# Optimization experiments

Hardware: AMD Instinct MI355X
Metric: run time of the kernel (lower is better)

Reference implementation:

```python
import math
import jax, jax.numpy as jnp
from jax import lax

D_MODEL = 1024
BATCH = 8
SEQ = 4096
DEPTH = 4

CHUNK = 64
Q_BLOCK = 128
D_FF = 2816
NORM_EPS = 1e-6

A_HEADS = 4
A_QK_DIM = 64
A_V_DIM = 2 * A_QK_DIM
A_WIDTH = A_HEADS * A_V_DIM
A_COLS = 3 * A_WIDTH

B_HEAD_DIM = 64
B_WIDTH = D_MODEL - A_WIDTH
B_HEADS = B_WIDTH // B_HEAD_DIM
B_DECAY_RANK = 64
B_A_RANK = 64
B_GATE_RANK = 128
B_VRES_RANK = 32
B_LN_EPS = 64e-5
B_COLS = 3 * B_WIDTH + B_DECAY_RANK + B_A_RANK + B_GATE_RANK
B_SPLITS = [B_WIDTH, 2 * B_WIDTH, 3 * B_WIDTH, 3 * B_WIDTH + B_DECAY_RANK,
            3 * B_WIDTH + B_DECAY_RANK + B_A_RANK]
EVEN_IN = A_COLS + B_COLS

C_HEADS = 4
C_QK_DIM = D_MODEL // C_HEADS
C_V_DIM = 2 * C_QK_DIM
C_QK_WIDTH = C_HEADS * C_QK_DIM
C_V_WIDTH = C_HEADS * C_V_DIM
ODD_IN = 2 * C_QK_WIDTH + 2 * C_V_WIDTH

N_EVEN = (DEPTH + 1) // 2
N_ODD = DEPTH // 2


def rms_norm(x, g, eps=NORM_EPS):
    xf = x.astype(jnp.float32)
    y = xf * lax.rsqrt(jnp.mean(xf * xf, axis=-1, keepdims=True) + eps)
    return (y * g.astype(jnp.float32)).astype(x.dtype)


def swiglu(x, w_gu, w_d):
    gate, up = jnp.split(x @ w_gu, 2, axis=-1)
    return (jax.nn.silu(gate) * up) @ w_d


def token_shift(z, mu):
    z_prev = jnp.pad(z, ((0, 0), (1, 0), (0, 0)))[:, :-1]
    return z + (z_prev - z) * mu


def diff_attention(q, k, v, lam):
    S_ = q.shape[1]
    q = q * (A_QK_DIM ** -0.5)
    slopes = 2.0 ** (-8.0 / A_HEADS * jnp.arange(1, A_HEADS + 1, dtype=jnp.float32))
    pos = jnp.arange(S_)
    chunk_id = pos // CHUNK
    outs = []
    for s0 in range(0, S_, Q_BLOCK):
        kend = s0 + Q_BLOCK
        scores = jnp.einsum('bqhmd,bkhmd->bhmqk', q[:, s0:kend], k[:, :kend]).astype(jnp.float32)
        dist = jnp.abs(pos[s0:kend][:, None] - pos[:kend][None, :]).astype(jnp.float32)
        bias = -slopes[:, None, None, None] * dist
        allowed = chunk_id[:kend][None, :] <= chunk_id[s0:kend][:, None]
        scores = jnp.where(allowed, scores + bias, -jnp.inf)
        p = jax.nn.softmax(scores, axis=-1)
        p = p[:, :, 0] - lam * p[:, :, 1]
        outs.append(jnp.einsum('bhqk,bkhe->bqhe', p.astype(v.dtype), v[:, :kend]))
    return jnp.concatenate(outs, axis=1)


def rwkv7_recurrence(r, w, k, v, kk, a):
    Bn, _, H, N = r.shape

    def step(state, inp):
        r_t, w_t, k_t, v_t, kk_t, a_t = inp
        sa = jnp.einsum('bhvk,bhk->bhv', state, -kk_t)
        state = (state * w_t[:, :, None, :]
                 + sa[..., None] * (kk_t * a_t)[:, :, None, :]
                 + v_t[..., None] * k_t[:, :, None, :])
        return state, jnp.einsum('bhvk,bhk->bhv', state, r_t)

    xs = tuple(jnp.moveaxis(t, 1, 0) for t in (r, w, k, v, kk, a))
    state0 = jnp.zeros((Bn, H, N, N), jnp.float32)
    _, y = lax.scan(step, state0, xs)
    return jnp.moveaxis(y, 0, 1)


def head_group_norm(y, w, b):
    Bn, S_ = y.shape[:2]
    mean = jnp.mean(y, axis=-1, keepdims=True)
    var = jnp.mean(jnp.square(y - mean), axis=-1, keepdims=True)
    yn = (y - mean) * lax.rsqrt(var + B_LN_EPS)
    return yn.reshape(Bn, S_, -1) * w + b


def rwkv7_time_mix(zb, mu, vec, w_up, a_up, g_up, v_first, vres):
    Bn, S_, _ = zb.shape
    f32 = jnp.float32
    zs = token_shift(zb.astype(f32), mu.astype(f32))
    r, k, v, xw, xa, xg = jnp.split(zs, B_SPLITS, axis=-1)
    w0, a0, k_k, k_a, r_k, ln_w, ln_b = vec.astype(f32)
    w = -jax.nn.softplus(-(w0 + jnp.tanh(xw) @ w_up.astype(f32))) - 0.5
    decay = jnp.exp(-jnp.exp(w))
    if vres is not None:
        v0, v_down, v_up = vres
        v = v + (v_first - v) * jax.nn.sigmoid(v0.astype(f32) + (v @ v_down.astype(f32)) @ v_up.astype(f32))
    a = jax.nn.sigmoid(a0 + xa @ a_up.astype(f32))
    g = jax.nn.sigmoid(xg) @ g_up.astype(f32)
    heads = lambda t: t.reshape(Bn, S_, B_HEADS, B_HEAD_DIM)
    kk = heads(k * k_k)
    kk = kk / jnp.maximum(jnp.sqrt(jnp.sum(kk * kk, axis=-1, keepdims=True)), 1e-12)
    k = k * (1.0 + (a - 1.0) * k_a)
    rh, kh, vh = heads(r), heads(k), heads(v)
    y = rwkv7_recurrence(rh, heads(decay), kh, vh, kk, heads(a))
    y = head_group_norm(y, ln_w, ln_b)
    r_k_h = r_k.reshape(B_HEADS, B_HEAD_DIM)
    bonus = jnp.sum(rh * kh * r_k_h, axis=-1, keepdims=True) * vh
    y = y + bonus.reshape(Bn, S_, B_WIDTH)
    return y * g, v


def diff_rwkv_mixer(h, w_in, w_out, lam_vecs, subln, lam_init, mu, vec, w_up, a_up, g_up, v_first, vres):
    Bn, S_, _ = h.shape
    z = h @ w_in
    za, zb = z[..., :A_COLS], z[..., A_COLS:]
    qa, ka, va = jnp.split(za, 3, axis=-1)
    qa = qa.reshape(Bn, S_, A_HEADS, 2, A_QK_DIM)
    ka = ka.reshape(Bn, S_, A_HEADS, 2, A_QK_DIM)
    va = va.reshape(Bn, S_, A_HEADS, A_V_DIM)
    lv = lam_vecs.astype(jnp.float32)
    lam = jnp.exp(jnp.sum(lv[0] * lv[1])) - jnp.exp(jnp.sum(lv[2] * lv[3])) + lam_init
    oa = diff_attention(qa, ka, va, lam)
    oa = rms_norm(oa, subln) * (1.0 - lam_init)
    ob, v_b = rwkv7_time_mix(zb, mu, vec, w_up, a_up, g_up, v_first, vres)
    mix = jnp.concatenate([oa.reshape(Bn, S_, A_WIDTH), ob.astype(h.dtype)], axis=-1)
    return mix @ w_out, v_b


def retention(q, k, v):
    Bn, S_, H, _ = q.shape
    dk, dv = q.shape[-1], v.shape[-1]
    n_chunks = S_ // CHUNK
    log_g = jnp.log(1.0 - 2.0 ** (-5.0 - jnp.arange(H, dtype=jnp.float32)))
    idx = jnp.arange(CHUNK, dtype=jnp.float32)
    intra = jnp.exp(log_g[:, None, None] * jnp.abs(idx[:, None] - idx[None, :]))
    q_decay = jnp.exp(log_g[:, None] * (idx + 1.0))
    k_decay = jnp.exp(log_g[:, None] * (CHUNK - 1.0 - idx))
    chunk_decay = jnp.exp(log_g * CHUNK)

    def to_chunks(t):
        return t.reshape(Bn, n_chunks, CHUNK, H, t.shape[-1]).transpose(1, 0, 3, 2, 4)

    def step(state, inp):
        qc, kc, vc = inp
        scores = jnp.einsum('bhid,bhjd->bhij', qc, kc) * intra
        y = (jnp.einsum('bhij,bhjv->bhiv', scores, vc)
             + jnp.einsum('bhid,bhdv->bhiv', qc, state) * q_decay[:, :, None])
        state = (state * chunk_decay[:, None, None]
                 + jnp.einsum('bhjd,bhjv->bhdv', kc * k_decay[:, :, None], vc))
        return state, y

    state0 = jnp.zeros((Bn, H, dk, dv), jnp.float32)
    _, y = lax.scan(step, state0, (to_chunks(q), to_chunks(k), to_chunks(v)))
    return y.transpose(1, 0, 3, 2, 4).reshape(Bn, S_, H, dv)


def retention_mixer(h, w_in, w_out):
    Bn, S_, _ = h.shape
    z = (h @ w_in).astype(jnp.float32)
    q, k, v, g = jnp.split(z, [C_QK_WIDTH, 2 * C_QK_WIDTH, 2 * C_QK_WIDTH + C_V_WIDTH], axis=-1)
    q = q.reshape(Bn, S_, C_HEADS, C_QK_DIM)
    k = k.reshape(Bn, S_, C_HEADS, C_QK_DIM) * (C_QK_DIM ** -0.5)
    v = v.reshape(Bn, S_, C_HEADS, C_V_DIM)
    y = retention(q, k, v)
    y = y * lax.rsqrt(jnp.mean(y * y, axis=-1, keepdims=True) + NORM_EPS)
    y = jax.nn.silu(g) * y.reshape(Bn, S_, C_V_WIDTH)
    return y.astype(h.dtype) @ w_out


def setup_inputs(seed: int = 0) -> dict:
    key = jax.random.key(seed)
    ks = jax.random.split(key, 24)
    nrm = lambda k, shape, s: s * jax.random.normal(k, shape, jnp.float32)
    x = nrm(ks[0], (BATCH, SEQ, D_MODEL), 1.0)
    norms = 1.0 + nrm(ks[1], (DEPTH, 6, D_MODEL), 0.05)
    ffn_wgu = nrm(ks[2], (DEPTH, 2, D_MODEL, 2 * D_FF), D_MODEL ** -0.5)
    ffn_wd = nrm(ks[3], (DEPTH, 2, D_FF, D_MODEL), D_FF ** -0.5)
    even_w_in = nrm(ks[4], (N_EVEN, D_MODEL, EVEN_IN), D_MODEL ** -0.5)
    even_w_out = nrm(ks[5], (N_EVEN, D_MODEL, D_MODEL), D_MODEL ** -0.5)
    diff_lam = nrm(ks[6], (N_EVEN, 4, A_QK_DIM), 0.1)
    diff_subln = 1.0 + nrm(ks[7], (N_EVEN, A_V_DIM), 0.05)
    rwkv_mu = jax.random.uniform(ks[8], (N_EVEN, B_COLS), jnp.float32)
    vshape = (N_EVEN, B_WIDTH)
    w0 = jnp.linspace(-6.0, -1.0, B_WIDTH, dtype=jnp.float32)[None, :] + nrm(ks[9], vshape, 0.1)
    a0 = nrm(ks[10], vshape, 0.1)
    k_k = 0.85 + nrm(ks[11], vshape, 0.05)
    k_a = 1.0 + nrm(ks[12], vshape, 0.05)
    r_k = nrm(ks[13], vshape, 0.1)
    ln_w = 1.0 + nrm(ks[14], vshape, 0.05)
    ln_b = nrm(ks[15], vshape, 0.02)
    rwkv_vec = jnp.stack([w0, a0, k_k, k_a, r_k, ln_w, ln_b], axis=1)
    rwkv_w_up = nrm(ks[16], (N_EVEN, B_DECAY_RANK, B_WIDTH), 0.1 * B_DECAY_RANK ** -0.5)
    rwkv_a_up = nrm(ks[17], (N_EVEN, B_A_RANK, B_WIDTH), 0.5 * B_A_RANK ** -0.5)
    rwkv_g_up = nrm(ks[18], (N_EVEN, B_GATE_RANK, B_WIDTH), B_GATE_RANK ** -0.5)
    rwkv_v0 = nrm(ks[19], (N_EVEN - 1, B_WIDTH), 0.1)
    rwkv_v_down = nrm(ks[20], (N_EVEN - 1, B_WIDTH, B_VRES_RANK), B_WIDTH ** -0.5)
    rwkv_v_up = nrm(ks[21], (N_EVEN - 1, B_VRES_RANK, B_WIDTH), 0.5 * B_VRES_RANK ** -0.5)
    odd_w_in = nrm(ks[22], (N_ODD, D_MODEL, ODD_IN), D_MODEL ** -0.5)
    odd_w_out = nrm(ks[23], (N_ODD, C_V_WIDTH, D_MODEL), C_V_WIDTH ** -0.5)
    return {'x': x, 'norms': norms, 'ffn_wgu': ffn_wgu, 'ffn_wd': ffn_wd,
            'even_w_in': even_w_in, 'even_w_out': even_w_out,
            'diff_lam': diff_lam, 'diff_subln': diff_subln,
            'rwkv_mu': rwkv_mu, 'rwkv_vec': rwkv_vec,
            'rwkv_w_up': rwkv_w_up, 'rwkv_a_up': rwkv_a_up, 'rwkv_g_up': rwkv_g_up,
            'rwkv_v0': rwkv_v0, 'rwkv_v_down': rwkv_v_down, 'rwkv_v_up': rwkv_v_up,
# ... rest of the reference not shown
```

## Files before the change

kernel.hip:

```cpp
#include <hip/hip_runtime.h>
#include <hip/hip_cooperative_groups.h>
#include <cstdio>
#include <cstdint>
namespace cg = cooperative_groups;

#define LAS __attribute__((address_space(3)))
#define DI __device__ __forceinline__
typedef unsigned short bf16_t;
typedef short bf16x8 __attribute__((ext_vector_type(8)));
typedef short s16x4 __attribute__((ext_vector_type(4)));
typedef float f32x4 __attribute__((ext_vector_type(4)));
typedef float f32x2 __attribute__((ext_vector_type(2)));
typedef unsigned u32x4 __attribute__((ext_vector_type(4)));
typedef unsigned u32x2 __attribute__((ext_vector_type(2)));
typedef __bf16 bf16x2_t __attribute__((ext_vector_type(2)));

#ifndef MK_PER_PHASE
#define MK_PER_PHASE 0
#endif

constexpr int M_TOK = 32768, SEQ = 4096, DM = 1024, DFF = 2816, NWAVES = 8, NTHR = 512;
constexpr int EVEN_IN = 3328, ODD_IN = 6144;
constexpr float NORM_EPS = 1e-6f;
constexpr float LOG2E = 1.4426950408889634f;

constexpr size_t MiB = 1u << 20;
constexpr size_t WS_CTL = 0, CTL_BYTES = 4096;
constexpr size_t WS_RINV = 1 * MiB;
constexpr size_t WS_WGU0 = 2 * MiB, WS_WD0 = 13 * MiB, WS_WIN = 19 * MiB, WS_WOUT = 31 * MiB, WS_WGU1 = 35 * MiB, WS_WD1 = 46 * MiB;
constexpr size_t WS_VFIRST = 52 * MiB;
constexpr size_t WS_TMP = 84 * MiB;
constexpr size_t WS_XB = WS_TMP, WS_F = WS_TMP + 64 * MiB;
constexpr size_t WS_BIG = 212 * MiB;
constexpr size_t WS_H = WS_BIG, WS_ZODD = WS_BIG, WS_MIXE = WS_BIG + 112 * MiB, WS_ZEVEN = WS_BIG + 176 * MiB;
constexpr size_t WS_RW = WS_TMP;
constexpr size_t RW_STRIDE = (size_t)M_TOK * 512;
constexpr size_t WS_YB = WS_TMP;
constexpr size_t WS_END = 596 * MiB;

constexpr int LDS_MAIN = 131072, LDS_BYTES = LDS_MAIN + 256;

DI float bf2f(unsigned short b) { return __uint_as_float((unsigned)b << 16); }
DI unsigned cvtpk(float lo, float hi) { f32x2 v = {lo, hi}; bf16x2_t b = __builtin_convertvector(v, bf16x2_t); return __builtin_bit_cast(unsigned, b); }
DI bf16_t f2bf(float f) { return (bf16_t)(cvtpk(f, 0.f) & 0xffffu); }
DI float wave_sum(float v) {
#pragma unroll
  for (int o = 1; o < 64; o <<= 1) v += __shfl_xor(v, o);
  return v;
}
DI float sigmoidf_(float x) { return __builtin_amdgcn_rcpf(1.f + __builtin_amdgcn_exp2f(-x * LOG2E)); }
DI float siluf_(float x) { return x * sigmoidf_(x); }
DI float tanhf_(float x) { return 2.f * sigmoidf_(2.f * x) - 1.f; }
// ... 181 lines not shown
  if (mode == 1) d0 = (n0 < DFF) ? 256 * (n0 / 128) + (n0 % 128) : 256 * ((n0 - DFF) / 128) + 128 + ((n0 - DFF) % 128);
  const int c = lane & 7;
#pragma unroll
  for (int j = 0; j < 4; ++j) { const int n = (lane >> 3) + 8 * j; const LAS float* s = scr + (8 * c) * 33 + n;
    u32x4 o; o.x = cvtpk(s[0 * 33], s[1 * 33]); o.y = cvtpk(s[2 * 33], s[3 * 33]); o.z = cvtpk(s[4 * 33], s[5 * 33]); o.w = cvtpk(s[6 * 33], s[7 * 33]);
    *(u32x4*)(WT + (size_t)(d0 + n) * K + k0 + 8 * c) = o; }
  asm volatile("s_waitcnt lgkmcnt(0)" ::: "memory");
}

DI void convert_layer(const Ctx& c, const Args& a, int L) {
  LAS float* scr = (LAS float*)(c.lds + c.wave * 16384);
  const int gw = c.bid * NWAVES + c.wave, NGW = c.G * NWAVES;
  const bool even = (L & 1) == 0; const int j = L >> 1;
  const float* norms = a.in[c.z + IN_NORMS] + (size_t)L * 6 * DM;
  const float* wgu0 = a.in[c.z + IN_WGU] + (size_t)(L * 2 + 0) * DM * 2 * DFF; const float* wgu1 = a.in[c.z + IN_WGU] + (size_t)(L * 2 + 1) * DM * 2 * DFF;
  const float* wd0 = a.in[c.z + IN_WD] + (size_t)(L * 2 + 0) * DFF * DM; const float* wd1 = a.in[c.z + IN_WD] + (size_t)(L * 2 + 1) * DFF * DM;
  const float* win = even ? a.in[c.z + IN_EWIN] + (size_t)j * DM * EVEN_IN : a.in[c.z + IN_OWIN] + (size_t)j * DM * ODD_IN;
  const float* wout = even ? a.in[c.z + IN_EWOUT] + (size_t)j * DM * DM : a.in[c.z + IN_OWOUT] + (size_t)j * 2048 * DM;
  const int NIN = even ? EVEN_IN : ODD_IN, KOUT = even ? DM : 2048;
  const int I_GU = (DM / 64) * (2 * DFF / 32), I_D = (DFF / 64) * (DM / 32), I_IN = (DM / 64) * (NIN / 32), I_OUT = (KOUT / 64) * (DM / 32);
  const int NIT = 2 * I_GU + 2 * I_D + I_IN + I_OUT;
  bf16_t* WGU0 = (bf16_t*)(c.ws + WS_WGU0); bf16_t* WGU1 = (bf16_t*)(c.ws + WS_WGU1); bf16_t* WD0 = (bf16_t*)(c.ws + WS_WD0); bf16_t* WD1 = (bf16_t*)(c.ws + WS_WD1);
  bf16_t* WIN = (bf16_t*)(c.ws + WS_WIN); bf16_t* WOUT = (bf16_t*)(c.ws + WS_WOUT);
  for (int it = gw; it < NIT; it += NGW) {
    int r = it;
    if (r < I_GU) { transpose_item(wgu0, DM, 2 * DFF, WGU0, 1, norms + 0 * DM, 0, 0, 1.f, scr, r, c.lane); continue; } r -= I_GU;
    if (r < I_GU) { transpose_item(wgu1, DM, 2 * DFF, WGU1, 1, norms + 4 * DM, 0, 0, 1.f, scr, r, c.lane); continue; } r -= I_GU;
    if (r < I_D) { transpose_item(wd0, DFF, DM, WD0, 0, nullptr, 0, 0, 1.f, scr, r, c.lane); continue; } r -= I_D;
    if (r < I_D) { transpose_item(wd1, DFF, DM, WD1, 0, nullptr, 0, 0, 1.f, scr, r, c.lane); continue; } r -= I_D;
    if (r < I_IN) { transpose_item(win, DM, NIN, WIN, 0, norms + 2 * DM, even ? 0 : 1024, even ? 0 : 2048, 0.0625f, scr, r, c.lane); continue; } r -= I_IN;
    transpose_item(wout, KOUT, DM, WOUT, 0, nullptr, 0, 0, 1.f, scr, r, c.lane);
  }
}

DI void rowpass(const Ctx& c, const float* xin, const bf16_t* F, const float* gain, float coef) {
  const int gw = c.bid * NWAVES + c.wave, NGW = c.G * NWAVES;
  bf16_t* XB = (bf16_t*)(c.ws + WS_XB); float* RINV = (float*)(c.ws + WS_RINV);
  f32x4 gv[4];
  if (F) {
#pragma unroll
    for (int j = 0; j < 4; ++j) gv[j] = *(const f32x4*)(gain + 256 * j + 4 * c.lane);
  }
  for (int row = gw; row < M_TOK; row += NGW) {
    const f32x4* xr = (const f32x4*)(xin + (size_t)row * DM) + c.lane;
    f32x4 v[4];
#pragma unroll
// ... 1 lines not shown
    if (F) {
      const u32x2* fr = (const u32x2*)(F + (size_t)row * DM) + c.lane;
      f32x4 f[4]; float ss = 0.f;
#pragma unroll
      for (int j = 0; j < 4; ++j) { const u32x2 w = fr[64 * j];
        f[j] = (f32x4){__uint_as_float(w.x << 16), __uint_as_float(w.x & 0xffff0000u), __uint_as_float(w.y << 16), __uint_as_float(w.y & 0xffff0000u)};
        ss += (f[j].x * f[j].x + f[j].y * f[j].y) + (f[j].z * f[j].z + f[j].w * f[j].w); }
      const float r = coef * __builtin_amdgcn_rsqf(wave_sum(ss) * (1.f / DM) + NORM_EPS);
#pragma unroll
      for (int j = 0; j < 4; ++j) v[j] = v[j] + f[j] * gv[j] * r;
    }
    float s2 = 0.f;
#pragma unroll
    for (int j = 0; j < 4; ++j) s2 += (v[j].x * v[j].x + v[j].y * v[j].y) + (v[j].z * v[j].z + v[j].w * v[j].w);
    s2 = wave_sum(s2);
    f32x4* xo = (f32x4*)(c.out + (size_t)row * DM) + c.lane;
    u32x2* xb = (u32x2*)(XB + (size_t)row * DM) + c.lane;
#pragma unroll
    for (int j = 0; j < 4; ++j) { xo[64 * j] = v[j]; u32x2 w; w.x = cvtpk(v[j].x, v[j].y); w.y = cvtpk(v[j].z, v[j].w); xb[64 * j] = w; }
    if (c.lane == 0) RINV[row] = __builtin_amdgcn_rsqf(s2 * (1.f / DM) + NORM_EPS);
  }
}

DI void rwkv_prep(const Ctx& c, const Args& a, int j) {
  const bf16_t* Z = (const bf16_t*)(c.ws + WS_ZEVEN);
  bf16_t* RW = (bf16_t*)(c.ws + WS_RW);
  bf16_t* VF = (bf16_t*)(c.ws + WS_VFIRST);
  const float* mu = a.in[c.z + IN_MU] + (size_t)j * 1792;
  const float* vec = a.in[c.z + IN_VEC] + (size_t)j * 7 * 512;
  const float* w_up = a.in[c.z + IN_WUP] + (size_t)j * 64 * 512;
  const float* a_up = a.in[c.z + IN_AUP] + (size_t)j * 64 * 512;
  const float* g_up = a.in[c.z + IN_GUP] + (size_t)j * 128 * 512;
  const bool vres = j > 0;
  const float* v0p = a.in[c.z + IN_V0] + (size_t)(j > 0 ? j - 1 : 0) * 512;
  const float* v_down = a.in[c.z + IN_VDOWN] + (size_t)(j > 0 ? j - 1 : 0) * 512 * 32;
  const float* v_up = a.in[c.z + IN_VUP] + (size_t)(j > 0 ? j - 1 : 0) * 32 * 512;
  LAS float* xs = (LAS float*)(c.lds);
  LAS float* vt = (LAS float*)(c.lds + 32768);
  LAS float* ut = (LAS float*)(c.lds + 98304);
  const int tid = c.tid, col = tid;
  const float mu_r = mu[col], mu_k = mu[512 + col], mu_v = mu[1024 + col];
  const float w0 = vec[col], a0 = vec[512 + col], k_k = vec[1024 + col], k_a = vec[1536 + col];
  for (int u = c.bid; u < M_TOK / 32; u += c.G) {
    const int t0 = u * 32; const bool first = (t0 % SEQ) == 0;
    __syncthreads();
    {
      const int cc = tid & 255, tg = tid >> 8; const float m = mu[1536 + cc];
      const int tb = t0 + tg * 16;
      float prev = (first && tg == 0) ? 0.f : bf2f(Z[(size_t)(tb - 1) * EVEN_IN + 3072 + cc]);
#pragma unroll 4
      for (int i = 0; i < 16; ++i) { const float cur = bf2f(Z[(size_t)(tb + i) * EVEN_IN + 3072 + cc]); const float zs = cur + (prev - cur) * m; prev = cur;
        const float val = cc < 64 ? tanhf_(zs) : (cc < 128 ? zs : sigmoidf_(zs)); xs[(tg * 16 + i) * 256 + cc] = val; }
    }
    __syncthreads();
#pragma unroll 1
    for (int hf = 0; hf < 2; ++hf) {
      float aw[16], aa[16], ag[16];
#pragma unroll
      for (int t = 0; t < 16; ++t) { aw[t] = 0.f; aa[t] = 0.f; ag[t] = 0.f; }
      const LAS float* xh = xs + hf * 16 * 256;
#pragma unroll 1
      for (int k = 0; k < 64; k += 4) {
        float ww[4], au[4];
#pragma unroll
        for (int e = 0; e < 4; ++e) { ww[e] = w_up[(size_t)(k + e) * 512 + col]; au[e] = a_up[(size_t)(k + e) * 512 + col]; }
#pragma unroll
        for (int t = 0; t < 16; ++t) { const f32x4 x1 = *(const LAS f32x4*)(xh + t * 256 + k); const f32x4 x2 = *(const LAS f32x4*)(xh + t * 256 + 64 + k);
          aw[t] += x1.x * ww[0] + x1.y * ww[1] + x1.z * ww[2] + x1.w * ww[3]; aa[t] += x2.x * au[0] + x2.y * au[1] + x2.z * au[2] + x2.w * au[3]; }
      }
#pragma unroll 1
      for (int k = 0; k < 128; k += 4) {
        float gg[4];
#pragma unroll
        for (int e = 0; e < 4; ++e) gg[e] = g_up[(size_t)(k + e) * 512 + col];
#pragma unroll
        for (int t = 0; t < 16; ++t) { const f32x4 x1 = *(const LAS f32x4*)(xh + t * 256 + 128 + k);
          ag[t] += x1.x * gg[0] + x1.y * gg[1] + x1.z * gg[2] + x1.w * gg[3]; }
      }
      const int tb = t0 + hf * 16;
      float pr, pk, pv;
      if (first && hf == 0) { pr = 0.f; pk = 0.f; pv = 0.f; }
      else { const bf16_t* zp = Z + (size_t)(tb - 1) * EVEN_IN + 1536 + col; pr = bf2f(zp[0]); pk = bf2f(zp[512]); pv = bf2f(zp[1024]); }
#pragma unroll
      for (int t = 0; t < 16; ++t) {
        const bf16_t* zp = Z + (size_t)(tb + t) * EVEN_IN + 1536 + col;
        const float cr = bf2f(zp[0]), ck = bf2f(zp[512]), cv = bf2f(zp[1024]);
        const float rr = cr + (pr - cr) * mu_r, kr = ck + (pk - ck) * mu_k, vv = cv + (pv - cv) * mu_v; pr = cr; pk = ck; pv = cv;
        const float ew = 0.60653065971f * sigmoidf_(w0 + aw[t]);
        const float av = sigmoidf_(a0 + aa[t]);
        const float kkr = kr * k_k; const float ss = wave_sum(kkr * kkr);
        const float kk = kkr / fmaxf(sqrtf(ss), 1e-12f);
        const float kmod = kr * (1.f + (av - 1.f) * k_a);
        const size_t o = (size_t)(tb + t) * 512 + col;
        RW[0 * RW_STRIDE + o] = f2bf(ew); RW[1 * RW_STRIDE + o] = f2bf(kk); RW[2 * RW_STRIDE + o] = f2bf(kk * av);
        RW[3 * RW_STRIDE + o] = f2bf(kmod); RW[4 * RW_STRIDE + o] = f2bf(rr); RW[6 * RW_STRIDE + o] = f2bf(ag[t]);
        if (!vres) { const bf16_t vb = f2bf(vv); RW[5 * RW_STRIDE + o] = vb; VF[o] = vb; }
        else vt[(hf * 16 + t) * 512 + col] = vv;
      }
    }
    if (vres) {
      __syncthreads();
      { const int t = tid >> 4, m2 = tid & 15; float u0 = 0.f, u1 = 0.f; const LAS float* vr = vt + t * 512;
#pragma unroll 4
        for (int q = 0; q < 512; ++q) { const float x = vr[q]; u0 += x * v_down[q * 32 + m2]; u1 += x * v_down[q * 32 + m2 + 16]; }
        ut[t * 32 + m2] = u0; ut[t * 32 + m2 + 16] = u1; }
      __syncthreads();
      float vu[32];
#pragma unroll
      for (int m = 0; m < 32; ++m) vu[m] = v_up[(size_t)m * 512 + col];
      const float v0c = v0p[col];
#pragma unroll 2
      for (int t = 0; t < 32; ++t) { float s = v0c;
#pragma unroll
        for (int m = 0; m < 32; ++m) s += ut[t * 32 + m] * vu[m];
        const float vv = vt[t * 512 + col]; const size_t o = (size_t)(t0 + t) * 512 + col; const float vf = bf2f(VF[o]);
        RW[5 * RW_STRIDE + o] = f2bf(vv + (vf - vv) * sigmoidf_(s)); }
    }
  }
}

DI void rwkv_scan_item(const Ctx& c, int item) {
  const int bh = item >> 1, half = item & 1, b = bh >> 3, h = bh & 7;
  const bf16_t* RW = (const bf16_t*)(c.ws + WS_RW);
  bf16_t* MIX = (bf16_t*)(c.ws + WS_MIXE);
  const int tid = c.tid, lane = c.lane, rg = lane >> 4, c4 = lane & 15, row = c.wave * 4 + rg;
  constexpr int BUF_F = 32 * 320 + 32 * 32;
  LAS float* buf0 = (LAS float*)c.lds;
  LAS float* ybuf = (LAS float*)c.lds + 2 * BUF_F;
  const size_t tokbase = (size_t)b * SEQ;
  const int i2 = tid & 255;
  const int l_step = i2 >> 3, l_c8 = i2 & 7, l_arr = tid >> 8;
  const bf16_t* src01 = RW + (size_t)l_arr * RW_STRIDE + (tokbase + l_step) * 512 + h * 64 + l_c8 * 8;
  const int vid = tid - 256;
  const bf16_t* srcv = RW + 5 * RW_STRIDE + (tokbase + ((vid >> 2) & 31)) * 512 + h * 64 + half * 32 + (vid & 3) * 8;
  bf16x8 p0, p1, p2;
  auto issue = [&](int ch) {
    const size_t off = (size_t)ch * 32 * 512;
    p0 = *(const bf16x8*)(src01 + off); p1 = *(const bf16x8*)(src01 + 2 * RW_STRIDE + off);
    if (tid < 256) p2 = *(const bf16x8*)(src01 + 4 * RW_STRIDE + off);
// ... 126 lines not shown
        }
    }
    if (has_next) stash((kt + 1) & 1);
    __syncthreads();
  }
  float inv[2];
#pragma unroll
  for (int m = 0; m < 2; ++m) { float l = lrun[m]; l += __shfl_xor(l, 16); l += __shfl_xor(l, 32); inv[m] = 1.f / l; }
  const float i1 = lam * inv[1];
  float ss = 0.f;
#pragma unroll
  for (int d = 0; d < 8; ++d)
#pragma unroll
    for (int e = 0; e < 4; ++e) { const float v = o[0][d][e] * inv[0] - o[1][d][e] * i1; o[0][d][e] = v; ss += v * v; }
  ss += __shfl_xor(ss, 16); ss += __shfl_xor(ss, 32);
  const float rn = __builtin_amdgcn_rsqf(ss * (1.f / 128.f) + NORM_EPS) * (1.f - lam_init);
  bf16_t* orow = MIX + (size_t)(q0 + l15) * 1024 + h * 128 + 4 * quad;
#pragma unroll
  for (int d = 0; d < 8; ++d) { const f32x4 g = *(const f32x4*)(subln + 16 * d + 4 * quad);
    u32x2 w; w.x = cvtpk(o[0][d][0] * rn * g.x, o[0][d][1] * rn * g.y); w.y = cvtpk(o[0][d][2] * rn * g.z, o[0][d][3] * rn * g.w);
    *(u32x2*)(orow + 16 * d) = w; }
}

DI void even_mixer(const Ctx& c, const Args& a, int j, int layer, unsigned* counter) {
  const float* lv = a.in[c.z + IN_LAM] + (size_t)j * 4 * 64;
  const float lam_init = 0.8f - 0.6f * __expf(-0.3f * (float)layer);
  const float d1 = wave_sum(lv[c.lane] * lv[64 + c.lane]), d2 = wave_sum(lv[128 + c.lane] * lv[192 + c.lane]);
  const float lam = __expf(d1) - __expf(d2) + lam_init;
  LAS int* qw = (LAS int*)(c.lds + LDS_MAIN + 64);
  constexpr int N_SCAN = 128, N_ATT = 8 * 4 * 32;
  for (;;) {
    __syncthreads();
    if (c.tid == 0) *qw = (int)atomicAdd(counter, 1u);
    __syncthreads();
    const int item = *qw;
    if (item >= N_SCAN + N_ATT) break;
#ifndef SKIP_SCAN
    if (item < N_SCAN) rwkv_scan_item(c, item);
    else
#endif
#ifndef SKIP_ATT
 { const int r = item - N_SCAN; const int c2 = 31 - (r >> 5), bh = r & 31; attn_unit(c, a, j, bh >> 2, bh & 3, c2, lam, lam_init); }
#endif
 ;
  }
}

DI void rwkv_post(const Ctx& c, const Args& a, int j) {
  const bf16_t* RW = (const bf16_t*)(c.ws + WS_RW);
  bf16_t* MIX = (bf16_t*)(c.ws + WS_MIXE);
  const float* vec = a.in[c.z + IN_VEC] + (size_t)j * 7 * 512;
  const int gw = c.bid * NWAVES + c.wave, NGW = c.G * NWAVES;
  for (int p = gw; p < M_TOK * 8; p += NGW) {
    const int t = p >> 3, h = p & 7, cc = h * 64 + c.lane; const size_t o = (size_t)t * 512 + cc;
    const float y = bf2f(MIX[(size_t)t * 1024 + 512 + cc]);
    const float r = bf2f(RW[4 * RW_STRIDE + o]), k = bf2f(RW[3 * RW_STRIDE + o]), v = bf2f(RW[5 * RW_STRIDE + o]), g = bf2f(RW[6 * RW_STRIDE + o]);
    const float mean = wave_sum(y) * (1.f / 64.f), d = y - mean, var = wave_sum(d * d) * (1.f / 64.f);
    const float yn = d * __builtin_amdgcn_rsqf(var + 64e-5f) * vec[5 * 512 + cc] + vec[6 * 512 + cc];
    const float bonus = wave_sum(r * k * vec[4 * 512 + cc]) * v;
    MIX[(size_t)t * 1024 + 512 + cc] = f2bf((yn + bonus) * g);
  }
}

DI void retention_unit(const Ctx& c, int bh, int slice) {
  const int b = bh >> 2, h = bh & 3;
  const bf16_t* Z = (const bf16_t*)(c.ws + WS_ZODD) + (size_t)b * SEQ * ODD_IN;
  bf16_t* YB = (bf16_t*)(c.ws + WS_YB) + (size_t)b * SEQ * 2048 + h * 512 + slice * 64;
// ... 96 lines not shown
    const bf16x8 y8 = *(const bf16x8*)(YB + (size_t)t * 2048 + h * 512 + c.lane * 8);
    bf16_t* gp = Z + (size_t)t * ODD_IN + 4096 + h * 512 + c.lane * 8;
    const bf16x8 g8 = *(const bf16x8*)gp;
    float y[8], g[8]; unpack8(y8, y); unpack8(g8, g);
    float ss = 0.f;
#pragma unroll
    for (int e = 0; e < 8; ++e) ss += y[e] * y[e];
    const float rn = __builtin_amdgcn_rsqf(wave_sum(ss) * (1.f / 512.f) + NORM_EPS);
#pragma unroll
    for (int e = 0; e < 8; ++e) y[e] = siluf_(g[e]) * y[e] * rn;
    u32x4 w; w.x = cvtpk(y[0], y[1]); w.y = cvtpk(y[2], y[3]); w.z = cvtpk(y[4], y[5]); w.w = cvtpk(y[6], y[7]);
    *(u32x4*)gp = w;
  }
}

enum { T_CONV = 0, T_GU_A, T_DOWN_A, T_ROW1, T_WIN, T_PREP, T_MIX, T_POST, T_WOUT, T_ROW3, T_GU_B, T_DOWN_B, T_RET, T_RETPOST, T_FINAL };
__global__ void __launch_bounds__(NTHR, 2) fwd_megakernel(Args args) {
  extern __shared__ __attribute__((aligned(16))) unsigned char lds_raw[];
  cg::grid_group grid = cg::this_grid();
  const int lo = args.ph_lo, hi = args.ph_hi;
#pragma unroll 1
  for (int ph = lo; ph < hi; ++ph) {
    Ctx c;
    { int tid = threadIdx.x, bid = blockIdx.x, G = gridDim.x, z = 0; unsigned char* ws = args.ws; float* out = args.out;
      asm volatile("" : "+v"(tid)); asm volatile("" : "+s"(bid), "+s"(G), "+s"(z)); asm volatile("" : "+s"(ws), "+s"(out));
      c.lds = (LAS unsigned char*)lds_raw; c.tid = tid; c.lane = tid & 63; c.wave = __builtin_amdgcn_readfirstlane(tid >> 6);
      c.G = G; c.bid = bid; c.z = z; c.ws = ws; c.out = out; }
    int L, k;
    if (ph < 12) { L = 0; k = ph; } else if (ph < 23) { L = 1; k = ph - 12; } else if (ph < 35) { L = 2; k = ph - 23; } else if (ph < 46) { L = 3; k = ph - 35; } else { L = 4; k = 0; }
    int type;
    if (L == 4) type = T_FINAL;
    else if ((L & 1) == 0) type = k;
    else type = (k <= 4) ? k : (k == 5 ? T_RET : (k == 6 ? T_RETPOST : k + 1));
    const bool even = (L & 1) == 0; const int j = L >> 1;
    const bool is_gemm = (type == T_GU_A || type == T_DOWN_A || type == T_WIN || type == T_WOUT || type == T_GU_B || type == T_DOWN_B);
    if (is_gemm) {
      pg8::Gemm g; pg8::EpiRT E;
      bf16_t* XB = (bf16_t*)(c.ws + WS_XB); bf16_t* F = (bf16_t*)(c.ws + WS_F); bf16_t* H = (bf16_t*)(c.ws + WS_H);
      const float* RINV = (const float*)(c.ws + WS_RINV);
      g.M = M_TOK;
      if (type == T_GU_A || type == T_GU_B) { g.A = XB; g.Bt = (const bf16_t*)(c.ws + (type == T_GU_A ? WS_WGU0 : WS_WGU1)); g.N = 2 * DFF; g.K = DM; g.lda = DM; g.ldb = DM; E.mode = 2; E.O = H; E.ldc = DFF; E.rs = RINV; }
      else if (type == T_DOWN_A || type == T_DOWN_B) { g.A = H; g.Bt = (const bf16_t*)(c.ws + (type == T_DOWN_A ? WS_WD0 : WS_WD1)); g.N = DM; g.K = DFF; g.lda = DFF; g.ldb = DFF; E.mode = 0; E.O = F; E.ldc = DM; E.rs = RINV; }
      else if (type == T_WIN) { const int NIN = even ? EVEN_IN : ODD_IN; g.A = XB; g.Bt = (const bf16_t*)(c.ws + WS_WIN); g.N = NIN; g.K = DM; g.lda = DM; g.ldb = DM; E.mode = 1; E.O = (bf16_t*)(c.ws + (even ? WS_ZEVEN : WS_ZODD)); E.ldc = NIN; E.rs = RINV; }
      else { if (even) { g.A = (const bf16_t*)(c.ws + WS_MIXE); g.K = DM; g.lda = DM; g.ldb = DM; } else { g.A = (const bf16_t*)(c.ws + WS_ZODD) + 4096; g.K = 2048; g.lda = ODD_IN; g.ldb = 2048; }
        g.Bt = (const bf16_t*)(c.ws + WS_WOUT); g.N = DM; E.mode = 0; E.O = F; E.ldc = DM; E.rs = RINV; }
      pg8::StaticOrder S; S.init(M_TOK, g.N, c.G, c.bid);
#ifndef SKIP_GEMM
      pg8::gemm_phase(c.lds, g, S, E);
#endif
    } else if (type == T_CONV || type == T_ROW1 || type == T_ROW3 || type == T_FINAL) {
      const float* xin = c.out; const bf16_t* F = (const bf16_t*)(c.ws + WS_F); const float* gain = nullptr; float coef = 0.5f;
      if (type == T_CONV) {
#ifndef SKIP_CONV
        convert_layer(c, args, L);
#endif
        if (L == 0) { xin = args.in[c.z + IN_X]; F = nullptr; } else gain = args.in[c.z + IN_NORMS] + (size_t)(L - 1) * 6 * DM + 5 * DM;
      } else if (type == T_ROW1) gain = args.in[c.z + IN_NORMS] + (size_t)L * 6 * DM + 1 * DM;
      else if (type == T_ROW3) { gain = args.in[c.z + IN_NORMS] + (size_t)L * 6 * DM + 3 * DM; coef = 1.0f; }
      else gain = args.in[c.z + IN_NORMS] + (size_t)3 * 6 * DM + 5 * DM;
#ifndef SKIP_ROW
      rowpass(c, xin, F, gain, coef);
#endif
    } else if (type == T_PREP) {
#ifndef SKIP_PREP
      rwkv_prep(c, args, j);
#endif
    } else if (type == T_MIX) {
#ifndef SKIP_MIX
      even_mixer(c, args, j, L, (unsigned*)(c.ws + WS_CTL) + 64 * j);
#endif
    } else if (type == T_POST) {
#ifndef SKIP_POST
      rwkv_post(c, args, j);
#endif
    } else if (type == T_RET) {
#ifndef SKIP_RET
      for (int u = c.bid; u < 256; u += c.G) retention_unit(c, u >> 3, u & 7);
#endif
    } else if (type == T_RETPOST) {
#ifndef SKIP_RETPOST
      retention_post(c);
#endif
    }
    if (ph + 1 < hi) grid.sync();
  }
}
constexpr int N_PHASES = 12 + 11 + 12 + 11 + 1;

extern "C" void kernel_launch(void* const* d_in, const int* in_sizes, int n_in, void* d_out, int out_size, void* d_ws, size_t ws_size, hipStream_t stream) {
  static int grid = 0;
  if (grid == 0) {
    if (n_in != 18 || out_size != M_TOK * DM || ws_size < WS_END) { fprintf(stderr, "kernel_launch: unexpected shapes (n_in %d, out %d, ws %zu, need %zu)\n", n_in, out_size, ws_size, (size_t)WS_END); grid = -1; return; }
    int dev = 0, cus = 0, per_cu = 0;
    hipGetDevice(&dev); hipDeviceGetAttribute(&cus, hipDeviceAttributeMultiprocessorCount, dev);
    if (hipFuncSetAttribute((const void*)fwd_megakernel, hipFuncAttributeMaxDynamicSharedMemorySize, LDS_BYTES) != hipSuccess) { fprintf(stderr, "kernel_launch: hipFuncSetAttribute failed\n"); grid = -1; return; }
    if (hipOccupancyMaxActiveBlocksPerMultiprocessor(&per_cu, (const void*)fwd_megakernel, NTHR, LDS_BYTES) != hipSuccess || per_cu < 1) { fprintf(stderr, "kernel_launch: occupancy query gives %d\n", per_cu); per_cu = 1; }
    (void)hipGetLastError();
    grid = cus * per_cu;
    if (grid > 256) grid = 256;
  }
  if (grid < 0) return;
  hipMemsetAsync((char*)d_ws + WS_CTL, 0, CTL_BYTES, stream);
  Args a{};
  for (int i = 0; i < 18; ++i) a.in[i] = (const float*)d_in[i];
  a.out = (float*)d_out; a.ws = (unsigned char*)d_ws;
// ... 10 lines not shown
```

Baseline: 11.44 ms.

## Move RWKV LoRA projections to MFMA and shard mixer work queues by XCD

The RWKV prep LoRA projections (decay, a, gate, v-residual down/up) change from scalar FP32 dot products to bf16 MFMA tiles. The LoRA weights are pre-transposed to bf16 in the workspace during the conversion phase, and the LDS staging buffers drop from float to bf16. The even-layer mixer work queue is split into eight per-XCD counters keyed by block id modulo 8, and retention units are remapped the same way, to improve L2 locality on the chiplet layout. Debug DUP_MASK duplication hooks replace the SKIP macros; they are off by default. Bf16 rounding of the LoRA inputs and weights adds approximation error, and the per-XCD queues can leave load imbalanced across chiplets.

```diff
diff --git a/kernel.hip b/kernel.hip
--- a/kernel.hip
+++ b/kernel.hip
@@ -15,6 +15,9 @@
 typedef unsigned u32x2 __attribute__((ext_vector_type(2)));
 typedef __bf16 bf16x2_t __attribute__((ext_vector_type(2)));
 
+#ifndef DUP_MASK
+#define DUP_MASK 0
+#endif
 #ifndef MK_PER_PHASE
 #define MK_PER_PHASE 0
 #endif
@@ -28,6 +31,7 @@
 constexpr size_t WS_CTL = 0, CTL_BYTES = 4096;
 constexpr size_t WS_RINV = 1 * MiB;
 constexpr size_t WS_WGU0 = 2 * MiB, WS_WD0 = 13 * MiB, WS_WIN = 19 * MiB, WS_WOUT = 31 * MiB, WS_WGU1 = 35 * MiB, WS_WD1 = 46 * MiB;
+constexpr size_t WS_LORA = 51 * MiB + 512 * 1024;
 constexpr size_t WS_VFIRST = 52 * MiB;
 constexpr size_t WS_TMP = 84 * MiB;
 constexpr size_t WS_XB = WS_TMP, WS_F = WS_TMP + 64 * MiB;
@@ -255,6 +259,20 @@
   const int NIT = 2 * I_GU + 2 * I_D + I_IN + I_OUT;
   bf16_t* WGU0 = (bf16_t*)(c.ws + WS_WGU0); bf16_t* WGU1 = (bf16_t*)(c.ws + WS_WGU1); bf16_t* WD0 = (bf16_t*)(c.ws + WS_WD0); bf16_t* WD1 = (bf16_t*)(c.ws + WS_WD1);
   bf16_t* WIN = (bf16_t*)(c.ws + WS_WIN); bf16_t* WOUT = (bf16_t*)(c.ws + WS_WOUT);
+  if (even) {
+    bf16_t* WUPT = (bf16_t*)(c.ws + WS_LORA); bf16_t* AUPT = WUPT + 512 * 64; bf16_t* GUPT = AUPT + 512 * 64; bf16_t* VDT = GUPT + 512 * 128; bf16_t* VUPT = VDT + 32 * 512;
+    const float* w_up = a.in[c.z + IN_WUP] + (size_t)j * 64 * 512; const float* a_up = a.in[c.z + IN_AUP] + (size_t)j * 64 * 512; const float* g_up = a.in[c.z + IN_GUP] + (size_t)j * 128 * 512;
+    const int NS = 16 + 16 + 32 + (j > 0 ? 8 : 0);
+    for (int it = gw; it < NS; it += NGW) {
+      int r = it;
+      if (r < 16) { transpose_item(w_up, 64, 512, WUPT, 0, nullptr, 0, 0, 1.f, scr, r, c.lane); continue; } r -= 16;
+      if (r < 16) { transpose_item(a_up, 64, 512, AUPT, 0, nullptr, 0, 0, 1.f, scr, r, c.lane); continue; } r -= 16;
+      if (r < 32) { transpose_item(g_up, 128, 512, GUPT, 0, nullptr, 0, 0, 1.f, scr, r, c.lane); continue; } r -= 32;
+      transpose_item(a.in[c.z + IN_VDOWN] + (size_t)(j - 1) * 512 * 32, 512, 32, VDT, 0, nullptr, 0, 0, 1.f, scr, r, c.lane);
+    }
+    if (j > 0) { const float* v_up = a.in[c.z + IN_VUP] + (size_t)(j - 1) * 32 * 512;
+      for (int e = c.bid * NTHR + c.tid; e < 32 * 512; e += c.G * NTHR) { const int n = e >> 5, k = e & 31; VUPT[e] = f2bf(v_up[(size_t)k * 512 + n]); } }
+  }
   for (int it = gw; it < NIT; it += NGW) {
     int r = it;
     if (r < I_GU) { transpose_item(wgu0, DM, 2 * DFF, WGU0, 1, norms + 0 * DM, 0, 0, 1.f, scr, r, c.lane); continue; } r -= I_GU;
@@ -302,25 +320,21 @@
   }
 }
 
+DI f32x4 ld_bf4(const bf16_t* p) { const u32x2 w = *(const u32x2*)p; return (f32x4){__uint_as_float(w.x << 16), __uint_as_float(w.x & 0xffff0000u), __uint_as_float(w.y << 16), __uint_as_float(w.y & 0xffff0000u)}; }
+DI void st_bf4(bf16_t* p, f32x4 v) { u32x2 w; w.x = cvtpk(v.x, v.y); w.y = cvtpk(v.z, v.w); *(u32x2*)p = w; }
 DI void rwkv_prep(const Ctx& c, const Args& a, int j) {
   const bf16_t* Z = (const bf16_t*)(c.ws + WS_ZEVEN);
   bf16_t* RW = (bf16_t*)(c.ws + WS_RW);
   bf16_t* VF = (bf16_t*)(c.ws + WS_VFIRST);
+  const bf16_t* WUPT = (const bf16_t*)(c.ws + WS_LORA); const bf16_t* AUPT = WUPT + 512 * 64; const bf16_t* GUPT = AUPT + 512 * 64;
+  const bf16_t* VDT = GUPT + 512 * 128; const bf16_t* VUPT = VDT + 32 * 512;
   const float* mu = a.in[c.z + IN_MU] + (size_t)j * 1792;
   const float* vec = a.in[c.z + IN_VEC] + (size_t)j * 7 * 512;
-  const float* w_up = a.in[c.z + IN_WUP] + (size_t)j * 64 * 512;
-  const float* a_up = a.in[c.z + IN_AUP] + (size_t)j * 64 * 512;
-  const float* g_up = a.in[c.z + IN_GUP] + (size_t)j * 128 * 512;
   const bool vres = j > 0;
   const float* v0p = a.in[c.z + IN_V0] + (size_t)(j > 0 ? j - 1 : 0) * 512;
-  const float* v_down = a.in[c.z + IN_VDOWN] + (size_t)(j > 0 ? j - 1 : 0) * 512 * 32;
-  const float* v_up = a.in[c.z + IN_VUP] + (size_t)(j > 0 ? j - 1 : 0) * 32 * 512;
-  LAS float* xs = (LAS float*)(c.lds);
-  LAS float* vt = (LAS float*)(c.lds + 32768);
-  LAS float* ut = (LAS float*)(c.lds + 98304);
-  const int tid = c.tid, col = tid;
-  const float mu_r = mu[col], mu_k = mu[512 + col], mu_v = mu[1024 + col];
-  const float w0 = vec[col], a0 = vec[512 + col], k_k = vec[1024 + col], k_a = vec[1536 + col];
+  constexpr int XS = 528, VS = 1040, US = 80;
+  LAS unsigned char* xsb = c.lds; LAS unsigned char* vsb = c.lds + 16896; LAS unsigned char* ub = c.lds + 50176;
+  const int tid = c.tid, lane = c.lane, w = c.wave, l15 = lane & 15, quad = lane >> 4;
   for (int u = c.bid; u < M_TOK / 32; u += c.G) {
     const int t0 = u * 32; const bool first = (t0 % SEQ) == 0;
     __syncthreads();
@@ -330,71 +344,88 @@
       float prev = (first && tg == 0) ? 0.f : bf2f(Z[(size_t)(tb - 1) * EVEN_IN + 3072 + cc]);
 #pragma unroll 4
       for (int i = 0; i < 16; ++i) { const float cur = bf2f(Z[(size_t)(tb + i) * EVEN_IN + 3072 + cc]); const float zs = cur + (prev - cur) * m; prev = cur;
-        const float val = cc < 64 ? tanhf_(zs) : (cc < 128 ? zs : sigmoidf_(zs)); xs[(tg * 16 + i) * 256 + cc] = val; }
+        const float val = cc < 64 ? tanhf_(zs) : (cc < 128 ? zs : sigmoidf_(zs)); *(LAS bf16_t*)(xsb + (tg * 16 + i) * XS + cc * 2) = f2bf(val); }
     }
     __syncthreads();
 #pragma unroll 1
-    for (int hf = 0; hf < 2; ++hf) {
-      float aw[16], aa[16], ag[16];
-#pragma unroll
-      for (int t = 0; t < 16; ++t) { aw[t] = 0.f; aa[t] = 0.f; ag[t] = 0.f; }
-      const LAS float* xh = xs + hf * 16 * 256;
+    for (int tt = 0; tt < 2; ++tt) {
+      const int t = t0 + 16 * tt + l15; const bool tfirst = (t % SEQ) == 0;
+      const LAS unsigned char* xr = xsb + (16 * tt + l15) * XS + quad * 16;
+      float ss = 0.f;
 #pragma unroll 1
-      for (int k = 0; k < 64; k += 4) {
-        float ww[4], au[4];
-#pragma unroll
-        for (int e = 0; e < 4; ++e) { ww[e] = w_up[(size_t)(k + e) * 512 + col]; au[e] = a_up[(size_t)(k + e) * 512 + col]; }
-#pragma unroll
-        for (int t = 0; t < 16; ++t) { const f32x4 x1 = *(const LAS f32x4*)(xh + t * 256 + k); const f32x4 x2 = *(const LAS f32x4*)(xh + t * 256 + 64 + k);
-          aw[t] += x1.x * ww[0] + x1.y * ww[1] + x1.z * ww[2] + x1.w * ww[3]; aa[t] += x2.x * au[0] + x2.y * au[1] + x2.z * au[2] + x2.w * au[3]; }
+      for (int ct = 0; ct < 4; ++ct) {
+        const int col = 64 * w + 16 * ct + 4 * quad;
+        const size_t wr = (size_t)(64 * w + 16 * ct + l15);
+        f32x4 x = {0.f, 0.f, 0.f, 0.f}, z = x;
+#pragma unroll
+        for (int ks = 0; ks < 2; ++ks) x = MFMA16(*(const bf16x8*)(WUPT + wr * 64 + 32 * ks + 8 * quad), *(const LAS bf16x8*)(xr + ks * 64), x);
+#pragma unroll
+        for (int ks = 0; ks < 4; ++ks) z = MFMA16(*(const bf16x8*)(GUPT + wr * 128 + 32 * ks + 8 * quad), *(const LAS bf16x8*)(xr + 256 + ks * 64), z);
+        const bf16_t* zp = Z + (size_t)t * EVEN_IN + 1536 + col;
+        const f32x4 cr = ld_bf4(zp), ck = ld_bf4(zp + 512), cv = ld_bf4(zp + 1024);
+        f32x4 pr = {0.f, 0.f, 0.f, 0.f}, pk = pr, pv = pr;
+        if (!tfirst) { pr = ld_bf4(zp - EVEN_IN); pk = ld_bf4(zp - EVEN_IN + 512); pv = ld_bf4(zp - EVEN_IN + 1024); }
+        const f32x4 mr = *(const f32x4*)(mu + col), mk = *(const f32x4*)(mu + 512 + col), mv = *(const f32x4*)(mu + 1024 + col);
+        const f32x4 w0 = *(const f32x4*)(vec + col), k_k = *(const f32x4*)(vec + 1024 + col);
+        const f32x4 rr = cr + (pr - cr) * mr, k1 = ck + (pk - ck) * mk, vv = cv + (pv - cv) * mv;
+        f32x4 ew;
+#pragma unroll
+        for (int e = 0; e < 4; ++e) ew[e] = 0.60653065971f * sigmoidf_(w0[e] + x[e]);
+        const f32x4 kkr = k1 * k_k; ss += (kkr.x * kkr.x + kkr.y * kkr.y) + (kkr.z * kkr.z + kkr.w * kkr.w);
+        const size_t o = (size_t)t * 512 + col;
+        st_bf4(RW + 0 * RW_STRIDE + o, ew); st_bf4(RW + 4 * RW_STRIDE + o, rr); st_bf4(RW + 6 * RW_STRIDE + o, z);
+        if (!vres) { st_bf4(RW + 5 * RW_STRIDE + o, vv); st_bf4(VF + o, vv); }
+        else { u32x2 wv; wv.x = cvtpk(vv.x, vv.y); wv.y = cvtpk(vv.z, vv.w); *(LAS u32x2*)(vsb + (16 * tt + l15) * VS + col * 2) = wv; }
       }
+      ss += __shfl_xor(ss, 16); ss += __shfl_xor(ss, 32);
+      const float rinv = 1.f / fmaxf(sqrtf(ss), 1e-12f);
 #pragma unroll 1
-      for (int k = 0; k < 128; k += 4) {
-        float gg[4];
-#pragma unroll
-        for (int e = 0; e < 4; ++e) gg[e] = g_up[(size_t)(k + e) * 512 + col];
-#pragma unroll
-        for (int t = 0; t < 16; ++t) { const f32x4 x1 = *(const LAS f32x4*)(xh + t * 256 + 128 + k);
-          ag[t] += x1.x * gg[0] + x1.y * gg[1] + x1.z * gg[2] + x1.w * gg[3]; }
-      }
-      const int tb = t0 + hf * 16;
-      float pr, pk, pv;
-      if (first && hf == 0) { pr = 0.f; pk = 0.f; pv = 0.f; }
-      else { const bf16_t* zp = Z + (size_t)(tb - 1) * EVEN_IN + 1536 + col; pr = bf2f(zp[0]); pk = bf2f(zp[512]); pv = bf2f(zp[1024]); }
-#pragma unroll
-      for (int t = 0; t < 16; ++t) {
-        const bf16_t* zp = Z + (size_t)(tb + t) * EVEN_IN + 1536 + col;
-        const float cr = bf2f(zp[0]), ck = bf2f(zp[512]), cv = bf2f(zp[1024]);
-        const float rr = cr + (pr - cr) * mu_r, kr = ck + (pk - ck) * mu_k, vv = cv + (pv - cv) * mu_v; pr = cr; pk = ck; pv = cv;
-        const float ew = 0.60653065971f * sigmoidf_(w0 + aw[t]);
-        const float av = sigmoidf_(a0 + aa[t]);
-        const float kkr = kr * k_k; const float ss = wave_sum(kkr * kkr);
-        const float kk = kkr / fmaxf(sqrtf(ss), 1e-12f);
-        const float kmod = kr * (1.f + (av - 1.f) * k_a);
-        const size_t o = (size_t)(tb + t) * 512 + col;
-        RW[0 * RW_STRIDE + o] = f2bf(ew); RW[1 * RW_STRIDE + o] = f2bf(kk); RW[2 * RW_STRIDE + o] = f2bf(kk * av);
-        RW[3 * RW_STRIDE + o] = f2bf(kmod); RW[4 * RW_STRIDE + o] = f2bf(rr); RW[6 * RW_STRIDE + o] = f2bf(ag[t]);
-        if (!vres) { const bf16_t vb = f2bf(vv); RW[5 * RW_STRIDE + o] = vb; VF[o] = vb; }
-        else vt[(hf * 16 + t) * 512 + col] = vv;
+      for (int ct = 0; ct < 4; ++ct) {
+        const int col = 64 * w + 16 * ct + 4 * quad;
+        const size_t wr = (size_t)(64 * w + 16 * ct + l15);
+        f32x4 y = {0.f, 0.f, 0.f, 0.f};
+#pragma unroll
+        for (int ks = 0; ks < 2; ++ks) y = MFMA16(*(const bf16x8*)(AUPT + wr * 64 + 32 * ks + 8 * quad), *(const LAS bf16x8*)(xr + 128 + ks * 64), y);
+        const bf16_t* zp = Z + (size_t)t * EVEN_IN + 1536 + 512 + col;
+        const f32x4 ck = ld_bf4(zp); f32x4 pk = {0.f, 0.f, 0.f, 0.f};
+        if (!tfirst) pk = ld_bf4(zp - EVEN_IN);
+        const f32x4 mk = *(const f32x4*)(mu + 512 + col), a0 = *(const f32x4*)(vec + 512 + col);
+        const f32x4 k_k = *(const f32x4*)(vec + 1024 + col), k_a = *(const f32x4*)(vec + 1536 + col);
+        const f32x4 k1 = ck + (pk - ck) * mk;
+        f32x4 a1;
+#pragma unroll
+        for (int e = 0; e < 4; ++e) a1[e] = sigmoidf_(a0[e] + y[e]);
+        const f32x4 kk = k1 * k_k * rinv;
+        const f32x4 kmod = k1 * (1.f + (a1 - 1.f) * k_a);
+        const size_t o = (size_t)t * 512 + col;
+        st_bf4(RW + 1 * RW_STRIDE + o, kk); st_bf4(RW + 2 * RW_STRIDE + o, kk * a1); st_bf4(RW + 3 * RW_STRIDE + o, kmod);
       }
     }
     if (vres) {
       __syncthreads();
-      { const int t = tid >> 4, m2 = tid & 15; float u0 = 0.f, u1 = 0.f; const LAS float* vr = vt + t * 512;
+      if (w < 4) { const int mt = w >> 1, tt = w & 1; f32x4 acc = {0.f, 0.f, 0.f, 0.f};
 #pragma unroll 4
-        for (int q = 0; q < 512; ++q) { const float x = vr[q]; u0 += x * v_down[q * 32 + m2]; u1 += x * v_down[q * 32 + m2 + 16]; }
-        ut[t * 32 + m2] = u0; ut[t * 32 + m2 + 16] = u1; }
+        for (int ks = 0; ks < 16; ++ks) acc = MFMA16(*(const bf16x8*)(VDT + (size_t)(16 * mt + l15) * 512 + 32 * ks + 8 * quad), *(const LAS bf16x8*)(vsb + (16 * tt + l15) * VS + (32 * ks + 8 * quad) * 2), acc);
+        u32x2 wv; wv.x = cvtpk(acc.x, acc.y); wv.y = cvtpk(acc.z, acc.w); *(LAS u32x2*)(ub + (16 * tt + l15) * US + (16 * mt + 4 * quad) * 2) = wv; }
       __syncthreads();
-      float vu[32];
-#pragma unroll
-      for (int m = 0; m < 32; ++m) vu[m] = v_up[(size_t)m * 512 + col];
-      const float v0c = v0p[col];
-#pragma unroll 2
-      for (int t = 0; t < 32; ++t) { float s = v0c;
-#pragma unroll
-        for (int m = 0; m < 32; ++m) s += ut[t * 32 + m] * vu[m];
-        const float vv = vt[t * 512 + col]; const size_t o = (size_t)(t0 + t) * 512 + col; const float vf = bf2f(VF[o]);
-        RW[5 * RW_STRIDE + o] = f2bf(vv + (vf - vv) * sigmoidf_(s)); }
+#pragma unroll 1
+      for (int ct = 0; ct < 4; ++ct) {
+        const int col = 64 * w + 16 * ct + 4 * quad;
+        const bf16x8 fu = *(const bf16x8*)(VUPT + (size_t)(64 * w + 16 * ct + l15) * 32 + 8 * quad);
+        const f32x4 v0 = *(const f32x4*)(v0p + col);
+#pragma unroll
+        for (int tt = 0; tt < 2; ++tt) {
+          f32x4 sacc = {0.f, 0.f, 0.f, 0.f};
+          sacc = MFMA16(fu, *(const LAS bf16x8*)(ub + (16 * tt + l15) * US + quad * 16), sacc);
+          const size_t o = (size_t)(t0 + 16 * tt + l15) * 512 + col;
+          const u32x2 wv = *(const LAS u32x2*)(vsb + (16 * tt + l15) * VS + col * 2);
+          const f32x4 vv = {__uint_as_float(wv.x << 16), __uint_as_float(wv.x & 0xffff0000u), __uint_as_float(wv.y << 16), __uint_as_float(wv.y & 0xffff0000u)};
+          const f32x4 vf = ld_bf4(VF + o); f32x4 r;
+#pragma unroll
+          for (int e = 0; e < 4; ++e) r[e] = vv[e] + (vf[e] - vv[e]) * sigmoidf_(v0[e] + sacc[e]);
+          st_bf4(RW + 5 * RW_STRIDE + o, r);
+        }
+      }
     }
   }
 }
@@ -567,27 +598,23 @@
     *(u32x2*)(orow + 16 * d) = w; }
 }
 
-DI void even_mixer(const Ctx& c, const Args& a, int j, int layer, unsigned* counter) {
+DI void even_mixer(const Ctx& c, const Args& a, int j, int layer, unsigned* counter, int it_lo, int it_hi) {
   const float* lv = a.in[c.z + IN_LAM] + (size_t)j * 4 * 64;
   const float lam_init = 0.8f - 0.6f * __expf(-0.3f * (float)layer);
   const float d1 = wave_sum(lv[c.lane] * lv[64 + c.lane]), d2 = wave_sum(lv[128 + c.lane] * lv[192 + c.lane]);
   const float lam = __expf(d1) - __expf(d2) + lam_init;
   LAS int* qw = (LAS int*)(c.lds + LDS_MAIN + 64);
-  constexpr int N_SCAN = 128, N_ATT = 8 * 4 * 32;
+  const int x = c.bid & 7;
+  unsigned* cnt = counter + x;
   for (;;) {
     __syncthreads();
-    if (c.tid == 0) *qw = (int)atomicAdd(counter, 1u);
+    if (c.tid == 0) *qw = (int)atomicAdd(cnt, 1u);
     __syncthreads();
     const int item = *qw;
-    if (item >= N_SCAN + N_ATT) break;
-#ifndef SKIP_SCAN
-    if (item < N_SCAN) rwkv_scan_item(c, item);
-    else
-#endif
-#ifndef SKIP_ATT
- { const int r = item - N_SCAN; const int c2 = 31 - (r >> 5), bh = r & 31; attn_unit(c, a, j, bh >> 2, bh & 3, c2, lam, lam_init); }
-#endif
- ;
+    if (item >= it_hi) break;
+    if (item < it_lo) continue;
+    if (item < 16) rwkv_scan_item(c, (x * 8 + (item >> 1)) * 2 + (item & 1));
+    else { const int r = item - 16; const int c2 = 31 - (r & 31), bh = x * 4 + (r >> 5); attn_unit(c, a, j, bh >> 2, bh & 3, c2, lam, lam_init); }
   }
 }
 
@@ -730,8 +757,9 @@
 #pragma unroll 1
   for (int ph = lo; ph < hi; ++ph) {
     Ctx c;
-    { int tid = threadIdx.x, bid = blockIdx.x, G = gridDim.x, z = 0; unsigned char* ws = args.ws; float* out = args.out;
-      asm volatile("" : "+v"(tid)); asm volatile("" : "+s"(bid), "+s"(G), "+s"(z)); asm volatile("" : "+s"(ws), "+s"(out));
+    { int tid = threadIdx.x, bid = blockIdx.x, G = gridDim.x, z = 0;
+      asm volatile("" : "+v"(tid)); asm volatile("" : "+s"(bid), "+s"(G), "+s"(z));
+      unsigned char* ws = args.ws + z; float* out = args.out + z;
       c.lds = (LAS unsigned char*)lds_raw; c.tid = tid; c.lane = tid & 63; c.wave = __builtin_amdgcn_readfirstlane(tid >> 6);
       c.G = G; c.bid = bid; c.z = z; c.ws = ws; c.out = out; }
     int L, k;
@@ -753,42 +781,31 @@
       else { if (even) { g.A = (const bf16_t*)(c.ws + WS_MIXE); g.K = DM; g.lda = DM; g.ldb = DM; } else { g.A = (const bf16_t*)(c.ws + WS_ZODD) + 4096; g.K = 2048; g.lda = ODD_IN; g.ldb = 2048; }
         g.Bt = (const bf16_t*)(c.ws + WS_WOUT); g.N = DM; E.mode = 0; E.O = F; E.ldc = DM; E.rs = RINV; }
       pg8::StaticOrder S; S.init(M_TOK, g.N, c.G, c.bid);
-#ifndef SKIP_GEMM
       pg8::gemm_phase(c.lds, g, S, E);
-#endif
+      if ((DUP_MASK >> type) & 1) pg8::gemm_phase(c.lds, g, S, E);
     } else if (type == T_CONV || type == T_ROW1 || type == T_ROW3 || type == T_FINAL) {
       const float* xin = c.out; const bf16_t* F = (const bf16_t*)(c.ws + WS_F); const float* gain = nullptr; float coef = 0.5f;
       if (type == T_CONV) {
-#ifndef SKIP_CONV
         convert_layer(c, args, L);
-#endif
+        if ((DUP_MASK >> T_CONV) & 1) convert_layer(c, args, L);
         if (L == 0) { xin = args.in[c.z + IN_X]; F = nullptr; } else gain = args.in[c.z + IN_NORMS] + (size_t)(L - 1) * 6 * DM + 5 * DM;
       } else if (type == T_ROW1) gain = args.in[c.z + IN_NORMS] + (size_t)L * 6 * DM + 1 * DM;
       else if (type == T_ROW3) { gain = args.in[c.z + IN_NORMS] + (size_t)L * 6 * DM + 3 * DM; coef = 1.0f; }
       else gain = args.in[c.z + IN_NORMS] + (size_t)3 * 6 * DM + 5 * DM;
-#ifndef SKIP_ROW
       rowpass(c, xin, F, gain, coef);
-#endif
     } else if (type == T_PREP) {
-#ifndef SKIP_PREP
       rwkv_prep(c, args, j);
-#endif
+      if ((DUP_MASK >> T_PREP) & 1) rwkv_prep(c, args, j);
     } else if (type == T_MIX) {
-#ifndef SKIP_MIX
-      even_mixer(c, args, j, L, (unsigned*)(c.ws + WS_CTL) + 64 * j);
-#endif
+      if (DUP_MASK & 0x10000) even_mixer(c, args, j, L, (unsigned*)(c.ws + WS_CTL) + 64 * j + 32, 0, 16);
+      if (DUP_MASK & 0x20000) even_mixer(c, args, j, L, (unsigned*)(c.ws + WS_CTL) + 64 * j + 48, 16, 144);
+      even_mixer(c, args, j, L, (unsigned*)(c.ws + WS_CTL) + 64 * j, 0, 144);
     } else if (type == T_POST) {
-#ifndef SKIP_POST
       rwkv_post(c, args, j);
-#endif
     } else if (type == T_RET) {
-#ifndef SKIP_RET
-      for (int u = c.bid; u < 256; u += c.G) retention_unit(c, u >> 3, u & 7);
-#endif
+      for (int u = c.bid; u < 256; u += c.G) { const int x = u & 7, slot = u >> 3; retention_unit(c, x * 4 + (slot >> 3), slot & 7); }
     } else if (type == T_RETPOST) {
-#ifndef SKIP_RETPOST
       retention_post(c);
-#endif
     }
     if (ph + 1 < hi) grid.sync();
   }
```

Result: faster. 11.12 ms (-2.8%).
